# Optimization experiments

Hardware: AMD Instinct MI355X
Metric: run time of the kernel (lower is better)

The kernel has to match this reference:

```python
import math
import jax, jax.numpy as jnp
from jax import lax
import numpy as np

D_MODEL = 2048
BATCH = 4
SEQ = 4096
DEPTH = 1
DEC_BATCH = 2
DEC_SEQ = 8192

N_MEM = 256
DA_HEADS = 8
DA_DIM = 128
DA_V = 2 * DA_DIM
DA_QK_W = DA_HEADS * 2 * DA_DIM
DA_V_W = DA_HEADS * DA_V
Q_BLOCK = 128
GDN_HEADS = 16
GDN_DK = 128
GDN_DV = 128
GDN_W = GDN_HEADS * GDN_DK
GDN_CONV = 5
GDN_CHUNK = 64
XA_HEADS = 4
XA_DIM = 128
XA_W = XA_HEADS * XA_DIM
D_FF = 5632
FFN_CONV = 3
N_BRANCH = 3
EPS = 1e-6
IN_SPLITS = (DA_QK_W, DA_QK_W, DA_V_W, 3 * GDN_W, GDN_W, 4 * GDN_HEADS, XA_W, N_BRANCH * D_MODEL)
W_IN = DA_QK_W + DA_QK_W + DA_V_W + 3 * GDN_W + GDN_W + 4 * GDN_HEADS + XA_W + N_BRANCH * D_MODEL


def rmsnorm(x, g):
    xf = x.astype(jnp.float32)
    y = xf * lax.rsqrt(jnp.mean(xf * xf, axis=-1, keepdims=True) + EPS)
    return (y * g.astype(jnp.float32)).astype(x.dtype)


def l2norm(x):
    xf = x.astype(jnp.float32)
    return xf * lax.rsqrt(jnp.sum(xf * xf, axis=-1, keepdims=True) + EPS)


def centred_dwconv(x, w, b):
    K = w.shape[0]
    p = K // 2
    S = x.shape[1]
    xp = jnp.pad(x, ((0, 0), (p, p), (0, 0)))
    out = xp[:, 0:S] * w[0]
    for j in range(1, K):
        out = out + xp[:, j:j + S] * w[j]
    if b is not None:
        out = out + b
    return out


def alibi_slopes(n):
    return jnp.asarray([2.0 ** (-8.0 * (h + 1) / n) for h in range(n)], dtype=jnp.float32)


def diff_attention(q, k, v, lam, slopes):
    B, S = q.shape[0], q.shape[1]
    nb = S // Q_BLOCK
    scale = DA_DIM ** -0.5
    kpos = jnp.arange(S, dtype=jnp.float32)
    qb = q.reshape(B, nb, Q_BLOCK, DA_HEADS, 2, DA_DIM).transpose(1, 0, 2, 3, 4, 5)

    def block(args):
        qi, i = args
        s = jnp.einsum('bqhmd,bkhmd->bhmqk', qi, k, preferred_element_type=jnp.float32) * scale
        qpos = (i * Q_BLOCK + jnp.arange(Q_BLOCK)).astype(jnp.float32)
        bias = -slopes[:, None, None, None] * jnp.abs(qpos[:, None] - kpos[None, :])
        p = jax.nn.softmax(s + bias, axis=-1)
        wts = p[:, :, 0] - lam * p[:, :, 1]
        return jnp.einsum('bhqk,bkhe->bqhe', wts.astype(v.dtype), v)

    out = lax.map(block, (qb, jnp.arange(nb)))
    return out.transpose(1, 0, 2, 3, 4).reshape(B, S, DA_HEADS, DA_V)


def gated_delta_chunked(q, k, v, g, beta):
    B, S, H, DK = q.shape
    DV = v.shape[-1]
    C = GDN_CHUNK
    N = S // C
    q = q.reshape(B, N, C, H, DK).transpose(0, 1, 3, 2, 4)
    k = k.reshape(B, N, C, H, DK).transpose(0, 1, 3, 2, 4)
    v = v.reshape(B, N, C, H, DV).transpose(0, 1, 3, 2, 4)
    g = jnp.cumsum(g.reshape(B, N, C, H).transpose(0, 1, 3, 2), axis=-1)
    beta = beta.reshape(B, N, C, H).transpose(0, 1, 3, 2)
    causal = jnp.tril(jnp.ones((C, C), dtype=bool))
    strict = jnp.tril(jnp.ones((C, C), dtype=bool), -1)
    decay = jnp.exp(jnp.where(causal, g[..., :, None] - g[..., None, :], -jnp.inf))
    kb = k * beta[..., None]
    lmat = jnp.where(strict, jnp.einsum('bnhcd,bnhed->bnhce', kb, k) * decay, 0.0)
    amat = lmat + jnp.eye(C, dtype=jnp.float32)
    rhs = jnp.concatenate([v * beta[..., None], kb * jnp.exp(g)[..., None]], axis=-1)
    sol = lax.linalg.triangular_solve(amat, rhs, left_side=True, lower=True, unit_diagonal=True)
    u = sol[..., :DV]
    w = sol[..., DV:]
    qk = jnp.where(causal, jnp.einsum('bnhcd,bnhed->bnhce', q, k) * decay, 0.0)
    q_dec = q * jnp.exp(g)[..., None]
    g_last = g[..., -1]
    k_dec = k * jnp.exp(g_last[..., None] - g)[..., None]

    def step(state, xs):
        qk_i, qd_i, u_i, w_i, kd_i, gl_i = xs
        v_new = u_i - jnp.einsum('bhcd,bhde->bhce', w_i, state)
        o = jnp.einsum('bhcd,bhde->bhce', qd_i, state) + jnp.einsum('bhce,bhef->bhcf', qk_i, v_new)
        state = state * jnp.exp(gl_i)[..., None, None] + jnp.einsum('bhcd,bhce->bhde', kd_i, v_new)
        return state, o

    xs = tuple(jnp.moveaxis(t, 1, 0) for t in (qk, q_dec, u, w, k_dec, g_last))
    state0 = jnp.zeros((B, H, DK, DV), jnp.float32)
    _, o = lax.scan(step, state0, xs)
    return o.transpose(1, 0, 3, 2, 4).reshape(B, S, H, DV)


def memory_attention(q, mem_n, w_mem_kv, q_norm, k_norm):
    B, M = mem_n.shape[0], mem_n.shape[1]
    kv = mem_n @ w_mem_kv
    mk, mv = jnp.split(kv, 2, axis=-1)
    mk = rmsnorm(mk.reshape(B, M, XA_HEADS, XA_DIM), k_norm)
    mv = mv.reshape(B, M, XA_HEADS, XA_DIM)
    q = rmsnorm(q, q_norm)
    s = jnp.einsum('bshd,bmhd->bhsm', q, mk, preferred_element_type=jnp.float32) * (XA_DIM ** -0.5)
    p = jax.nn.softmax(s, axis=-1)
    o = jnp.einsum('bhsm,bmhd->bshd', p.astype(mv.dtype), mv)
    return o.reshape(q.shape[0], q.shape[1], XA_W)


def encoder_layer(x, mem, lambda_init, g_mix, g_mem, w_in, b_gate, da_q_norm, da_k_norm, da_lambda,
                  da_subln, gdn_conv_w, gdn_A_log, gdn_dt_bias, gdn_out_norm, xa_q_norm, xa_k_norm,
                  w_mem_kv, p_attn, p_gdn, p_mem, w_o, g_ffn, w_up, ffn_conv_w, ffn_conv_b, w_down):
    f32 = jnp.float32
    B, S, _ = x.shape
    h = rmsnorm(x, g_mix)
    proj = h @ w_in
    idx = [int(i) for i in np.cumsum(IN_SPLITS)[:-1]]
    da_q, da_k, da_v, gdn_qkv, gdn_z, gdn_ab, xa_q, gate_logit = jnp.split(proj, idx, axis=-1)
    gates = jax.nn.sigmoid((gate_logit + b_gate).astype(f32)).astype(x.dtype)
    gates = gates.reshape(B, S, N_BRANCH, D_MODEL)

    q = rmsnorm(da_q.reshape(B, S, DA_HEADS, 2, DA_DIM), da_q_norm)
    k = rmsnorm(da_k.reshape(B, S, DA_HEADS, 2, DA_DIM), da_k_norm)
    v = da_v.reshape(B, S, DA_HEADS, DA_V)
    lp = da_lambda.astype(f32)
    lam = jnp.exp(jnp.sum(lp[0] * lp[1])) - jnp.exp(jnp.sum(lp[2] * lp[3])) + lambda_init
    o = diff_attention(q, k, v, lam, alibi_slopes(DA_HEADS))
    a_out = (rmsnorm(o, da_subln) * (1.0 - lambda_init)).reshape(B, S, DA_V_W)

    qkv = jax.nn.silu(centred_dwconv(gdn_qkv, gdn_conv_w, None))
    gq, gk, gv = jnp.split(qkv, 3, axis=-1)
    gq = l2norm(gq.reshape(B, S, GDN_HEADS, GDN_DK)) * (GDN_DK ** -0.5)
    gk = l2norm(gk.reshape(B, S, GDN_HEADS, GDN_DK))
    gv = gv.reshape(B, S, GDN_HEADS, GDN_DV).astype(f32)
    ab = gdn_ab.astype(f32).reshape(B, S, 4, GDN_HEADS)
    beta = jax.nn.sigmoid(ab[:, :, 0:2])
    g = -jnp.exp(gdn_A_log.astype(f32)) * jax.nn.softplus(ab[:, :, 2:4] + gdn_dt_bias.astype(f32))
    o_f = gated_delta_chunked(gq, gk, gv, g[:, :, 0], beta[:, :, 0])
    o_b = jnp.flip(gated_delta_chunked(jnp.flip(gq, 1), jnp.flip(gk, 1), jnp.flip(gv, 1),
                                       jnp.flip(g[:, :, 1], 1), jnp.flip(beta[:, :, 1], 1)), 1)
    od = rmsnorm(o_f + o_b, gdn_out_norm) * jax.nn.silu(gdn_z.reshape(B, S, GDN_HEADS, GDN_DV).astype(f32))
    d_out = od.reshape(B, S, GDN_W).astype(x.dtype)

    c_out = memory_attention(xa_q.reshape(B, S, XA_HEADS, XA_DIM), rmsnorm(mem, g_mem), w_mem_kv,
                             xa_q_norm, xa_k_norm)

    merged = (gates[:, :, 0] * (a_out @ p_attn) + gates[:, :, 1] * (d_out @ p_gdn)
              + gates[:, :, 2] * (c_out @ p_mem))
    x = x + merged @ w_o

    h2 = rmsnorm(x, g_ffn)
    gt, up = jnp.split(h2 @ w_up, 2, axis=-1)
    gt = centred_dwconv(gt, ffn_conv_w, ffn_conv_b)
    x = x + (jax.nn.silu(gt) * up) @ w_down
    return x


def run_trunk(x, mem, g_mix, g_mem, w_in, b_gate, da_q_norm, da_k_norm, da_lambda, da_subln,
              gdn_conv_w, gdn_A_log, gdn_dt_bias, gdn_out_norm, xa_q_norm, xa_k_norm, w_mem_kv,
              p_attn, p_gdn, p_mem, w_o, g_ffn, w_up, ffn_conv_w, ffn_conv_b, w_down):
    for l in range(DEPTH):
        lambda_init = 0.8 - 0.6 * math.exp(-0.3 * l)
        x = encoder_layer(x, mem, lambda_init, g_mix[l], g_mem[l], w_in[l], b_gate[l], da_q_norm[l],
                          da_k_norm[l], da_lambda[l], da_subln[l], gdn_conv_w[l], gdn_A_log[l],
                          gdn_dt_bias[l], gdn_out_norm[l], xa_q_norm[l], xa_k_norm[l], w_mem_kv[l],
                          p_attn[l], p_gdn[l], p_mem[l], w_o[l], g_ffn[l], w_up[l], ffn_conv_w[l],
                          ffn_conv_b[l], w_down[l])
    return x


def setup_inputs(seed: int = 0) -> dict:
    key = jax.random.key(seed)
    ks = jax.random.split(key, 32)
    f32 = jnp.float32
    L = DEPTH

    def nrm(k, shape, scale):
        return jax.random.normal(k, shape, f32) * scale

    def gain(k, shape):
        return 1.0 + 0.01 * jax.random.normal(k, shape, f32)

    dt = jnp.exp(jax.random.uniform(ks[10], (L, 2, GDN_HEADS), f32, math.log(1e-3), math.log(1e-1)))
    return {
        'x_prompt': nrm(ks[0], (BATCH, SEQ, D_MODEL), 1.0),
        'x_sample': nrm(ks[1], (DEC_BATCH, DEC_SEQ, D_MODEL), 1.0),
        'mem_prompt': nrm(ks[2], (BATCH, N_MEM, D_MODEL), 1.0),
        'mem_sample': nrm(ks[3], (DEC_BATCH, N_MEM, D_MODEL), 1.0),
        'g_mix': gain(ks[4], (L, D_MODEL)),
        'g_mem': gain(ks[5], (L, D_MODEL)),
        'w_in': nrm(ks[6], (L, D_MODEL, W_IN), D_MODEL ** -0.5),
        'b_gate': nrm(ks[7], (L, N_BRANCH * D_MODEL), 0.01),
        'da_q_norm': gain(ks[8], (L, DA_DIM)),
        'da_k_norm': gain(ks[9], (L, DA_DIM)),
        'da_lambda': nrm(ks[11], (L, 4, DA_DIM), 0.1),
        'da_subln': gain(ks[12], (L, DA_V)),
        'gdn_conv_w': nrm(ks[13], (L, GDN_CONV, 3 * GDN_W), GDN_CONV ** -0.5),
        'gdn_A_log': jnp.log(jax.random.uniform(ks[14], (L, 2, GDN_HEADS), f32, 1.0, 16.0)),
        'gdn_dt_bias': dt + jnp.log(-jnp.expm1(-dt)),
        'gdn_out_norm': gain(ks[15], (L, GDN_DV)),
        'xa_q_norm': gain(ks[16], (L, XA_DIM)),
        'xa_k_norm': gain(ks[17], (L, XA_DIM)),
        'w_mem_kv': nrm(ks[18], (L, D_MODEL, 2 * XA_W), D_MODEL ** -0.5),
        'p_attn': nrm(ks[19], (L, DA_V_W, D_MODEL), DA_V_W ** -0.5),
        'p_gdn': nrm(ks[20], (L, GDN_W, D_MODEL), GDN_W ** -0.5),
        'p_mem': nrm(ks[21], (L, XA_W, D_MODEL), XA_W ** -0.5),
        'w_o': nrm(ks[22], (L, D_MODEL, D_MODEL), D_MODEL ** -0.5),
        'g_ffn': gain(ks[23], (L, D_MODEL)),
        'w_up': nrm(ks[24], (L, D_MODEL, 2 * D_FF), D_MODEL ** -0.5),
        'ffn_conv_w': nrm(ks[25], (L, FFN_CONV, D_FF), FFN_CONV ** -0.5),
        'ffn_conv_b': nrm(ks[26], (L, D_FF), 0.01),
        'w_down': nrm(ks[27], (L, D_FF, D_MODEL), D_FF ** -0.5),
    }


# ... rest of the reference not shown
```

## Files before the change

### kernel.hip

```cpp
#include <hip/hip_runtime.h>
#include <hip/hip_cooperative_groups.h>
#include <cstdio>
#include <cstdint>
namespace cg = cooperative_groups;

namespace pg8 {
#define PG8_LAS __attribute__((address_space(3)))
typedef unsigned short bf16_t;
typedef short bf16x8 __attribute__((ext_vector_type(8)));
typedef float f32x4 __attribute__((ext_vector_type(4)));
typedef unsigned u32x4 __attribute__((ext_vector_type(4)));
constexpr int BM = 256, BK = 64, HALF = 128, HTB = HALF * BK * 2  , STAGE_BYTES = 8 * HTB, NXCD = 8, WGM = 8;

__host__ __device__ __forceinline__ int lds_byte(int r, int c) { const int st = (r >> 4) * 2 + (c >> 5), rr = r & 15, cc = c & 31, ob = rr * 64 + cc * 2; return st * 1024 + (ob ^ (((ob >> 9) & 1) << 5)); }
__host__ __device__ __forceinline__ void stage_rc(int b, int& R, int& C) { const int st = b / 1024, sb = b % 1024, swz = sb ^ (((sb >> 9) & 1) << 5); R = (st >> 1) * 16 + swz / 64; C = (st & 1) * 32 + (swz % 64) / 2; }
__host__ __device__ __forceinline__ int perm32(int rho) { const int n = rho >> 4, i = rho & 15; return 8 * (i >> 2) + 4 * n + (i & 3); }

struct Unit { int pm, pn; };
struct Gemm { const bf16_t* A; const bf16_t* Bt; int M, N, K; };

struct StaticOrder {
    int nM, nN, nwg, G, c;
    __host__ __device__ void init(int M, int N, int G_, int c_) { nM = M / BM; nN = N / BM; nwg = nM * nN; G = G_; c = c_; }
    __host__ __device__ bool next(int i, Unit& u) const {
        const long L = (long)i * G + c; if (L >= nwg) return false;
        int wgid = (int)L; { const int q = nwg / NXCD, r = nwg % NXCD, xcd = wgid % NXCD, off = wgid / NXCD; wgid = (xcd < r ? xcd * (q + 1) : r * (q + 1) + (xcd - r) * q) + off; }
        const int nig = WGM * nN, gid = wgid / nig, fm = gid * WGM, gsz = (nM - fm) < WGM ? (nM - fm) : WGM;
        u.pm = fm + ((wgid % nig) % gsz); u.pn = (wgid % nig) / gsz; return true;
    }
    __device__ __forceinline__ void a_ready(const Unit&) const {}
    __device__ __forceinline__ void done(const Unit&) const {}
};

typedef float f32x2_cv __attribute__((ext_vector_type(2))); typedef __bf16 bf16x2_cv __attribute__((ext_vector_type(2)));
__device__ __forceinline__ unsigned cvt_pk_bf16(float lo, float hi) { f32x2_cv v = {lo, hi}; bf16x2_cv b = __builtin_convertvector(v, bf16x2_cv); return __builtin_bit_cast(unsigned, b); }
template <class F> struct EpiRow8 {
    static constexpr bool PERM = true, AFTER_DRAIN = false; F f;
    __device__ __forceinline__ void operator()(const f32x4 (&acc)[2][2][4][2], const Unit& u, int wr, int wc, int fr, int fq) const {
        const int row0 = u.pm * BM + wr * 64 + fr, col0 = u.pn * BM + wc * 32 + 8 * fq;
#pragma unroll
        for (int ai = 0; ai < 2; ++ai)
#pragma unroll
            for (int m = 0; m < 4; ++m)
#pragma unroll
                for (int bj = 0; bj < 2; ++bj) f(row0 + ai * HALF + m * 16, col0 + bj * HALF, acc[ai][bj][m][0], acc[ai][bj][m][1]);
    }
};
template <class Epi, class Sched, bool ALIGN_EPI = false, bool SP2 = false>
__device__ __forceinline__ void gemm_phase(PG8_LAS unsigned char* lds, const Gemm g, const Sched& S, const Epi& E) {
    int tid_ = threadIdx.x; asm volatile("" : "+v"(tid_));
    const int tid = tid_, wid = __builtin_amdgcn_readfirstlane(tid >> 6), lane = tid & 63, wr = wid >> 2, wc = wid & 3, fr = lane & 15, fq = lane >> 4;
    const int K = g.K, nt = K / BK;
    unsigned voffA[2], voffB[2];
#pragma unroll
    for (int i = 0; i < 2; ++i) { int R, C; stage_rc(tid * 16 + i * 8192, R, C); const int Rb = Epi::PERM ? ((R & ~31) + perm32(R & 31)) : R;
        voffA[i] = (unsigned)(R * K + C) * 2u; voffB[i] = (unsigned)(Rb * K + C) * 2u; }
    const size_t kstep = (size_t)(BK * 2);
    const size_t hstep = (size_t)HALF * K * 2;
// ... 103 lines not shown
#undef PG8_WAIT_V
#undef PG8_WAIT_L
#undef PG8_BAR
#undef PG8_SCHED
}
}

#define LAS __attribute__((address_space(3)))
typedef unsigned short bf16;
typedef short bf16x8 __attribute__((ext_vector_type(8)));
typedef short s16x4 __attribute__((ext_vector_type(4)));
typedef float f32x4 __attribute__((ext_vector_type(4)));
typedef float f32x16 __attribute__((ext_vector_type(16)));
typedef unsigned u32x4 __attribute__((ext_vector_type(4)));
typedef unsigned u32x2 __attribute__((ext_vector_type(2)));

constexpr int DM = 2048, TG = 16384, NPROJ = 12800, NP1 = 13056, NP1B = 8192, DFF = 5632;
constexpr int C_DAQ = 0, C_DAK = 2048, C_DAV = 4096, C_GDN = 6144, C_XAQ = 12288;
constexpr float EPS = 1e-6f, LOG2E = 1.4426950408889634f, QSCALE = 0.08838834764831845f * 1.4426950408889634f;
constexpr int NTHR = 512, NWV = 8;

constexpr size_t WS_CTL = 0, WS_H = 65536, WS_AB = WS_H + (size_t)TG * DM * 2, WS_MEMN = WS_AB + (size_t)TG * 64 * 4,
                 WS_MEMKV = WS_MEMN + (size_t)1024 * DM * 2, WS_COUT = WS_MEMKV + (size_t)1024 * 1024 * 2, WS_GDNB = WS_COUT + (size_t)TG * 512 * 2,
                 WS_W = WS_GDNB + (size_t)TG * DM * 2, WS_BIG = WS_W + (size_t)69206016, WS_HALO = WS_BIG + (size_t)TG * NPROJ * 2, WS_SSQ = WS_HALO + (size_t)256 * 4 * 6144 * 2, WS_SS2 = WS_SSQ + (size_t)TG * 16 * 4, WS_END = WS_SS2 + (size_t)TG * 8 * 4;
constexpr size_t W_WINA = 0, W_WMKV = (size_t)NP1 * DM * 2;
constexpr size_t W_WINB = 0, W_PA = (size_t)NP1B * DM * 2, W_PD = W_PA + (size_t)DM * DM * 2, W_PM = W_PD + (size_t)DM * DM * 2, W_WO = W_PM + (size_t)DM * 512 * 2;
constexpr size_t W_UP = 0, W_DOWN = (size_t)2 * DFF * DM * 2;
static_assert(W_WO + (size_t)DM * DM * 2 <= 69206016 && W_DOWN + (size_t)DM * DFF * 2 <= 69206016 && W_WMKV + (size_t)1024 * DM * 2 <= 69206016, "R_W");
constexpr int LDS_BYTES = 159744;

struct Params {
    const float* x[2]; const float* mem[2]; float* out[2];
    const float *g_mix, *g_mem, *w_in, *b_gate, *da_q_norm, *da_k_norm, *da_lambda, *da_subln, *gdn_conv_w, *gdn_A_log, *gdn_dt_bias, *gdn_out_norm,
                *xa_q_norm, *xa_k_norm, *w_mem_kv, *p_attn, *p_gdn, *p_mem, *w_o, *g_ffn, *w_up, *ffn_conv_w, *ffn_conv_b, *w_down;
    unsigned char* ws;
};

constexpr int LDS_TBL = 0, LDS_WQ = 256, LDS_PH = 512;
enum { T_X0, T_X1, T_MEM0, T_MEM1, T_OUT0, T_OUT1, T_GMIX, T_GMEM, T_WIN, T_BGATE, T_DAQN, T_DAKN, T_DALAM, T_DASUB, T_GCONV, T_GALOG, T_GDT, T_GON, T_XQN, T_XKN, T_WMKV, T_PA, T_PD, T_PM, T_WO, T_GFFN, T_WUP, T_FCW, T_FCB, T_WDOWN, T_WS, T_N };
__device__ __forceinline__ const float* tptr(const LAS unsigned char* lds, int i) {
    const LAS unsigned* t = (const LAS unsigned*)(lds + LDS_TBL) + 2 * i; unsigned lo = t[0], hi = t[1];
    lo = __builtin_amdgcn_readfirstlane(lo); hi = __builtin_amdgcn_readfirstlane(hi);
    return (const float*)(((unsigned long long)hi << 32) | (unsigned long long)lo);
}
__device__ __forceinline__ unsigned f2bf(float f) { return pg8::cvt_pk_bf16(f, 0.f) & 0xffffu; }
__device__ __forceinline__ unsigned pk2(float lo, float hi) { return pg8::cvt_pk_bf16(lo, hi); }
__device__ __forceinline__ float bf2f(unsigned short b) { return __builtin_bit_cast(float, (unsigned)b << 16); }
// ... 33 lines not shown
            *(u32x4*)(WT + (size_t)(row0 + n0 + n) * K + k0 + 8 * sc) = o; }
        asm volatile("s_waitcnt lgkmcnt(0)" ::: "memory");
    }
}
__device__ __forceinline__ void rms_row(const float* xrow, const float* gain, bf16* orow, int lane) {
    const f32x4* xr = (const f32x4*)xrow + lane; const f32x4* gr = (const f32x4*)gain + lane;
    f32x4 v[8]; float s = 0.f;
#pragma unroll
    for (int j = 0; j < 8; ++j) { v[j] = xr[64 * j]; s += (v[j].x * v[j].x + v[j].y * v[j].y) + (v[j].z * v[j].z + v[j].w * v[j].w); }
    const float inv = rsq_(wave_sum(s) * (1.f / DM) + EPS);
    u32x2* o8 = (u32x2*)orow + lane;
#pragma unroll
    for (int j = 0; j < 8; ++j) { const f32x4 g = gr[64 * j]; u32x2 w; w.x = pk2(v[j].x * inv * g.x, v[j].y * inv * g.y); w.y = pk2(v[j].z * inv * g.z, v[j].w * inv * g.w); o8[64 * j] = w; }
}

__device__ __forceinline__ u32x4 pack_v(f32x4 v0, f32x4 v1) { u32x4 w; w.x = pg8::cvt_pk_bf16(v0[0], v0[1]); w.y = pg8::cvt_pk_bf16(v0[2], v0[3]); w.z = pg8::cvt_pk_bf16(v1[0], v1[1]); w.w = pg8::cvt_pk_bf16(v1[2], v1[3]); return w; }
struct F_P1 { bf16* proj; float* ab;
    __device__ __forceinline__ void operator()(int row, int col, f32x4 v0, f32x4 v1) const {
        if (col < NPROJ) *(u32x4*)(proj + (size_t)row * NPROJ + col) = pack_v(v0, v1);
        else if (col < NPROJ + 64) { float* p = ab + (size_t)row * 64 + (col - NPROJ); *(f32x4*)p = v0; *(f32x4*)(p + 4) = v1; } } };
struct F_Bf16 { bf16* O; int ldc;
    __device__ __forceinline__ void operator()(int row, int col, f32x4 v0, f32x4 v1) const { *(u32x4*)(O + (size_t)row * ldc + col) = pack_v(v0, v1); } };
struct F_P1b { bf16* z; bf16* gates; const float* bg;
    __device__ __forceinline__ void operator()(int row, int col, f32x4 v0, f32x4 v1) const {
        if (col < DM) *(u32x4*)(z + (size_t)row * DM + col) = pack_v(v0, v1);
        else { const int c2 = col - DM; const f32x4 b0 = *(const f32x4*)(bg + c2), b1 = *(const f32x4*)(bg + c2 + 4);
#pragma unroll
            for (int e = 0; e < 4; ++e) { v0[e] = sigmoidf_(v0[e] + b0[e]); v1[e] = sigmoidf_(v1[e] + b1[e]); }
            *(u32x4*)(gates + (size_t)row * 6144 + c2) = pack_v(v0, v1); } } };
struct F_Merge { const bf16* gates; bf16* merged; int first;
    __device__ __forceinline__ void operator()(int row, int col, f32x4 v0, f32x4 v1) const {
        float g[8]; unpack8(*(const u32x4*)(gates + (size_t)row * 6144 + col), g);
        float r[8];
#pragma unroll
        for (int e = 0; e < 4; ++e) { r[e] = g[e] * v0[e]; r[4 + e] = g[4 + e] * v1[e]; }
        bf16* mp = merged + (size_t)row * DM + col;
        if (!first) { float pv[8]; unpack8(*(const u32x4*)mp, pv);
#pragma unroll
            for (int e = 0; e < 8; ++e) r[e] += pv[e]; }
        *(u32x4*)mp = pack8(r); } };
struct F_Wo { const float* x; float* out;
    __device__ __forceinline__ void operator()(int row, int col, f32x4 v0, f32x4 v1) const {
        const size_t o = (size_t)row * DM + col; *(f32x4*)(out + o) = *(const f32x4*)(x + o) + v0; *(f32x4*)(out + o + 4) = *(const f32x4*)(x + o + 4) + v1; } };
struct F_Up { bf16* gt; bf16* up;
    __device__ __forceinline__ void operator()(int row, int col, f32x4 v0, f32x4 v1) const {
        if (col < DFF) *(u32x4*)(gt + (size_t)row * DFF + col) = pack_v(v0, v1); else *(u32x4*)(up + (size_t)row * DFF + (col - DFF)) = pack_v(v0, v1); } };
struct F_Down { float* out;
    __device__ __forceinline__ void operator()(int row, int col, f32x4 v0, f32x4 v1) const {
        const size_t o = (size_t)row * DM + col; *(f32x4*)(out + o) = *(const f32x4*)(out + o) + v0; *(f32x4*)(out + o + 4) = *(const f32x4*)(out + o + 4) + v1; } };

struct EpiP1 {
    static constexpr bool PERM = true, AFTER_DRAIN = false;
    bf16* proj; float* ab; const float* gq; const float* gk; const float* gx; LAS float* exch; bf16* halo;
    __device__ __forceinline__ void operator()(const pg8::f32x4 (&acc)[2][2][4][2], const pg8::Unit& u, int wr, int wc, int fr, int fq) const {
        const int colt = u.pn * 256, row0 = u.pm * 256 + wr * 64 + fr, col0 = colt + wc * 32 + 8 * fq;
        const bool normed = (colt < C_DAV) || (colt >= C_XAQ && colt < NPROJ);
        if (normed) {
#pragma unroll
            for (int ai = 0; ai < 2; ++ai)
#pragma unroll
                for (int m = 0; m < 4; ++m)
#pragma unroll
                    for (int bj = 0; bj < 2; ++bj) { const pg8::f32x4 a = acc[ai][bj][m][0], b = acc[ai][bj][m][1];
                        float s = (a[0] * a[0] + a[1] * a[1]) + (a[2] * a[2] + a[3] * a[3]) + (b[0] * b[0] + b[1] * b[1]) + (b[2] * b[2] + b[3] * b[3]);
                        s += __shfl_xor(s, 16); s += __shfl_xor(s, 32);
                        if (fq == 0) exch[((ai * 128 + wr * 64 + m * 16 + fr) * 2 + bj) * 4 + wc] = s; }
            asm volatile("s_waitcnt lgkmcnt(0)" ::: "memory"); __builtin_amdgcn_s_barrier(); asm volatile("" ::: "memory");
            const float scale = (colt >= C_DAK && colt < C_DAV) ? 1.f : QSCALE; const int go = wc * 32 + 8 * fq;
            f32x4 g0, g1;
            if (colt < C_DAK) { g0 = *(const f32x4*)(gq + go); g1 = *(const f32x4*)(gq + go + 4); }
            else if (colt < C_DAV) { g0 = *(const f32x4*)(gk + go); g1 = *(const f32x4*)(gk + go + 4); }
            else { g0 = *(const f32x4*)(gx + go); g1 = *(const f32x4*)(gx + go + 4); }
// ... 34 lines not shown
#pragma unroll
                for (int m = 0; m < 4; ++m)
#pragma unroll
                    for (int bj = 0; bj < 2; ++bj) { const pg8::f32x4 a = acc[ai][bj][m][0], b = acc[ai][bj][m][1];
                        float s = (a[0] * a[0] + a[1] * a[1]) + (a[2] * a[2] + a[3] * a[3]) + (b[0] * b[0] + b[1] * b[1]) + (b[2] * b[2] + b[3] * b[3]);
                        s += __shfl_xor(s, 16); s += __shfl_xor(s, 32);
                        if (fq == 0) exch[((ai * 128 + wr * 64 + m * 16 + fr) * 2 + bj) * 4 + wc] = s; }
            asm volatile("s_waitcnt lgkmcnt(0)" ::: "memory"); __builtin_amdgcn_s_barrier(); asm volatile("" ::: "memory");
        }
        const int go = wc * 32 + 8 * fq; const f32x4 g0 = *(const f32x4*)(gk + go), g1 = *(const f32x4*)(gk + go + 4);
#pragma unroll
        for (int ai = 0; ai < 2; ++ai)
#pragma unroll
            for (int m = 0; m < 4; ++m)
#pragma unroll
                for (int bj = 0; bj < 2; ++bj) { pg8::f32x4 a = acc[ai][bj][m][0], b = acc[ai][bj][m][1];
                    if (normed) { const f32x4 t = *(const LAS f32x4*)(exch + ((ai * 128 + wr * 64 + m * 16 + fr) * 2 + bj) * 4);
                        const float inv = rsq_(((t[0] + t[1]) + (t[2] + t[3])) * (1.f / 128.f) + EPS);
#pragma unroll
                        for (int e = 0; e < 4; ++e) { a[e] *= inv * g0[e]; b[e] *= inv * g1[e]; } }
                    *(u32x4*)(O + (size_t)(row0 + ai * 128 + m * 16) * 1024 + col0 + bj * 128) = pack_v(a, b); }
    }
};
struct EpiWo {
    static constexpr bool PERM = true, AFTER_DRAIN = false;
    const float* x; float* out; bf16* a2; const float* gffn; float* ss; LAS float* exch;
    __device__ __forceinline__ void operator()(const pg8::f32x4 (&acc)[2][2][4][2], const pg8::Unit& u, int wr, int wc, int fr, int fq) const {
        const int row0 = u.pm * 256 + wr * 64 + fr, col0 = u.pn * 256 + wc * 32 + 8 * fq;
        f32x4 g[2][2];
#pragma unroll
        for (int bj = 0; bj < 2; ++bj) { g[bj][0] = *(const f32x4*)(gffn + col0 + bj * 128); g[bj][1] = *(const f32x4*)(gffn + col0 + bj * 128 + 4); }
#pragma unroll
        for (int ai = 0; ai < 2; ++ai)
#pragma unroll
            for (int m = 0; m < 4; ++m) { float s = 0.f;
#pragma unroll
                for (int bj = 0; bj < 2; ++bj) { const size_t o = (size_t)(row0 + ai * 128 + m * 16) * DM + col0 + bj * 128;
                    const f32x4 a = *(const f32x4*)(x + o) + acc[ai][bj][m][0], b = *(const f32x4*)(x + o + 4) + acc[ai][bj][m][1];
                    *(f32x4*)(out + o) = a; *(f32x4*)(out + o + 4) = b;
                    s += (a[0] * a[0] + a[1] * a[1]) + (a[2] * a[2] + a[3] * a[3]) + (b[0] * b[0] + b[1] * b[1]) + (b[2] * b[2] + b[3] * b[3]);
                    *(u32x4*)(a2 + o) = pack_v(a * g[bj][0], b * g[bj][1]); }
                s += __shfl_xor(s, 16); s += __shfl_xor(s, 32);
                if (fq == 0) exch[(ai * 128 + wr * 64 + m * 16 + fr) * 4 + wc] = s; }
        asm volatile("s_waitcnt lgkmcnt(0)" ::: "memory"); __builtin_amdgcn_s_barrier(); asm volatile("" ::: "memory");
        const int t = wr * 256 + wc * 64 + fq * 16 + fr;
        if (t < 256) { const f32x4 p = *(const LAS f32x4*)(exch + t * 4); ss[(size_t)(u.pm * 256 + t) * 8 + u.pn] = (p[0] + p[1]) + (p[2] + p[3]); }
    }
};
struct F_UpN { bf16* gt; bf16* up; const float* ss;
    __device__ __forceinline__ void operator()(int row, int col, f32x4 v0, f32x4 v1) const {
        const f32x4 p0 = *(const f32x4*)(ss + (size_t)row * 8), p1 = *(const f32x4*)(ss + (size_t)row * 8 + 4);
        const float rinv = rsq_((((p0[0] + p0[1]) + (p0[2] + p0[3])) + ((p1[0] + p1[1]) + (p1[2] + p1[3]))) * (1.f / DM) + EPS);
        v0 = v0 * rinv; v1 = v1 * rinv;
        if (col < DFF) *(u32x4*)(gt + (size_t)row * DFF + col) = pack_v(v0, v1); else *(u32x4*)(up + (size_t)row * DFF + (col - DFF)) = pack_v(v0, v1); } };
template <class F> __device__ __forceinline__ void run_gemm(LAS unsigned char* lds, const bf16* A, const bf16* Bt, int M, int N, int K, const F& f) {
    pg8::Gemm g{A, Bt, M, N, K}; pg8::StaticOrder S; S.init(M, N, (int)gridDim.x, (int)blockIdx.x);
    pg8::EpiRow8<F> E{f};
#ifndef NO_GEMM
    pg8::gemm_phase<pg8::EpiRow8<F>, pg8::StaticOrder, true, true>(lds, g, S, E);
#endif
}

namespace att {
constexpr int D = 128, NW = 8, QBLK = 32, KVBLK = 64;
constexpr int SHM_V = KVBLK * D * 2, SHM_K = KVBLK * D * 2, SHM_ATTN = 2 * SHM_V + 2 * SHM_K + NW * 64 * 4;
constexpr int OFF_STASH = SHM_ATTN, OFF_SSQ = OFF_STASH + 65536, ATT_LDS = OFF_SSQ + 1024;
constexpr float THR2 = 11.5f;
#define KSWZ(row, colB) ((row) * 256 + ((colB) ^ (((row) & 7) << 4)))
#define SBAR() __builtin_amdgcn_sched_barrier(0)
__device__ __forceinline__ int crow(int r, int hi) { return (r & 3) + 8 * (r >> 2) + 4 * hi; }
__device__ __forceinline__ unsigned cvtpk(float lo, float hi) { return pg8::cvt_pk_bf16(lo, hi); }

template <bool ALIBI>
__device__ __forceinline__ void partialSM(f32x16& p0, f32x16& p1, float& m_reg, float& mn, float& alpha, float dq, float slope2, int mode) {
  float b0 = 0.f, b1 = 0.f;
  if (ALIBI) {
    if (mode != 0) {
      const float sl = mode > 0 ? slope2 : -slope2;
#pragma unroll
      for (int r = 0; r < 16; ++r) { const float c = (float)((r & 3) + 8 * (r >> 2)); p0[r] = fmaf(sl, c, p0[r]); p1[r] = fmaf(sl, c, p1[r]); }
      b0 = -sl * dq; b1 = -sl * (dq - 32.f);
    } else {
// ... 590 lines not shown
        t[T_GFFN] = (unsigned long long)P.g_ffn;
        t[T_WUP] = (unsigned long long)P.w_up;
        t[T_FCW] = (unsigned long long)P.ffn_conv_w;
        t[T_FCB] = (unsigned long long)P.ffn_conv_b;
        t[T_WDOWN] = (unsigned long long)P.w_down;
        t[T_WS] = (unsigned long long)P.ws;
    }
    if (threadIdx.x == 0) { ((LAS unsigned*)(lds + 272))[0] = 0u; ((LAS unsigned*)(lds + 272))[1] = 0u; }
    __syncthreads();
#define TP(i) tptr(lds, i)
    const XcdBarrier xbar = xcd_barrier_post((unsigned*)(P.ws + WS_CTL) + 1024, (volatile LAS unsigned*)(lds + 272));
#define GSYNC() xcd_barrier(xbar)
#define WSB ((unsigned char*)TP(T_WS))
#define H ((bf16*)(WSB + WS_H))
#define AB ((float*)(WSB + WS_AB))
#define MEMN ((bf16*)(WSB + WS_MEMN))
#define MEMKV ((bf16*)(WSB + WS_MEMKV))
#define COUT ((bf16*)(WSB + WS_COUT))
#define GDNB ((bf16*)(WSB + WS_GDNB))
#define RW (WSB + WS_W)
#define PROJ ((bf16*)(WSB + WS_BIG))
#define HALO ((bf16*)(WSB + WS_HALO))
#define SSQ ((float*)(WSB + WS_SSQ))
#define SS2 ((float*)(WSB + WS_SS2))
#define H2 ((bf16*)(WSB + WS_GDNB))
#define ZB ((bf16*)(WSB + WS_BIG))
#define GATES (ZB + (size_t)TG * DM)
#define GT ((bf16*)(WSB + WS_BIG))
#define UP (GT + (size_t)TG * DFF)
#define WDN ((bf16*)(WSB + WS_BIG + (size_t)369098752))
#define PHASE_IDS() int tq = threadIdx.x; asm volatile("" : "+v"(tq));   \
    const int tid = tq, lane = tid & 63, wave = __builtin_amdgcn_readfirstlane(tid >> 6), gw = blockIdx.x * NWV + wave; \
    LAS float* scr = (LAS float*)(lds + LDS_PH + wave * 16896); (void)lane; (void)gw; (void)scr; (void)tid
#pragma unroll 1
    for (int g = 0; g < 2; ++g) {
        const int B = g ? 2 : 4, S = g ? 8192 : 4096, NMEM = B * 256;

#define X (TP(T_X0 + g))
#define OUT ((float*)TP(T_OUT0 + g))
#define MEMX (TP(T_MEM0 + g))
#define GDNF ((bf16*)OUT)
#define AOUT (GDNF + (size_t)TG * DM)
        p0_phase(lds, g, NGW);
        GSYNC();
        if (gridDim.x == 0x7fffffffu) grid.sync();
#ifndef GEMM_REPS
#define GEMM_REPS 1
#endif
// ... 52 lines not shown
                {}
            }
            if (rep == 0) {
                constexpr int NSL = 128;
                for (;;) {
                    __syncthreads();
                    if (tid == 0) wq[0] = atomicAdd((unsigned*)(WSB + WS_CTL) + 64 * g + 32, 1u);
                    __syncthreads();
                    const int sl = (int)wq[0];
                    if (sl >= NSL) break;
                    const int gw = sl * NWV + wave; const int NGW = NSL * NWV;
                    transpose_job(TP(T_WIN), 21056, 12288, 2048, DM, (bf16*)(RW + W_WINB), 0, scr, gw, NGW, lane);
                    transpose_job(TP(T_WIN), 21056, 14912, 6144, DM, (bf16*)(RW + W_WINB), 2048, scr, gw, NGW, lane);
                    transpose_job(TP(T_PA), DM, 0, DM, DM, (bf16*)(RW + W_PA), 0, scr, gw, NGW, lane);
                    transpose_job(TP(T_PD), DM, 0, DM, DM, (bf16*)(RW + W_PD), 0, scr, gw, NGW, lane);
                    transpose_job(TP(T_PM), DM, 0, DM, 512, (bf16*)(RW + W_PM), 0, scr, gw, NGW, lane);
                    transpose_job(TP(T_WO), DM, 0, DM, DM, (bf16*)(RW + W_WO), 0, scr, gw, NGW, lane);
                }
            }
            if (rep + 1 < P3_REPS) GSYNC();
        }
        GSYNC();
        for (int rp = 0; rp < GEMM_REPS; ++rp)
        run_gemm(lds + LDS_PH, H, (const bf16*)(RW + W_WINB), TG, NP1B, DM, F_P1b{ZB, GATES, TP(T_BGATE)});
        GSYNC();
        {
            PHASE_IDS();
            const int l16 = lane & 15, sub = lane >> 4; const float* gon = TP(T_GON);
            { bf16* gf = GDNF; const bf16* gb = GDNB; const bf16* zb = ZB;
              for (int it0 = gw; it0 < TG * 4; it0 += 4 * NGW) {
                size_t off[4]; u32x4 ra[4], rb[4], rz[4];
#pragma unroll
                for (int u = 0; u < 4; ++u) { const int it = it0 + u * NGW, row = it >> 2, hd = (it & 3) * 4 + sub; off[u] = (size_t)row * DM + hd * 128 + l16 * 8;
                    ra[u] = *(const u32x4*)(gf + off[u]); rb[u] = *(const u32x4*)(gb + off[u]); rz[u] = *(const u32x4*)(zb + off[u]); }
#pragma unroll
                for (int u = 0; u < 4; ++u) { float a[8], b[8], z[8]; unpack8(ra[u], a); unpack8(rb[u], b); unpack8(rz[u], z);
                    float ss = 0.f;
#pragma unroll
                    for (int e = 0; e < 8; ++e) { a[e] += b[e]; ss += a[e] * a[e]; }
                    ss += __shfl_xor(ss, 1); ss += __shfl_xor(ss, 2); ss += __shfl_xor(ss, 4); ss += __shfl_xor(ss, 8);
                    const float inv = rsq_(ss * (1.f / 128.f) + EPS);
#pragma unroll
                    for (int e = 0; e < 8; ++e) a[e] = a[e] * inv * gon[l16 * 8 + e] * (z[e] * sigmoidf_(z[e]));
                    *(u32x4*)(gf + off[u]) = pack8(a); } } }
        }
        {
            PHASE_IDS();
            const int l32 = lane & 31, sub = lane >> 5; const float* subln = TP(T_DASUB);
            { bf16* ao = AOUT; const float* sq = SSQ; const f32x4 g0 = *(const f32x4*)(subln + l32 * 8), g1 = *(const f32x4*)(subln + l32 * 8 + 4);
              for (int it0 = gw; it0 < TG * 4; it0 += 8 * NGW) {
                bf16* ap[8]; u32x4 ra[8]; float t0[8], t1[8];
#pragma unroll
                for (int u = 0; u < 8; ++u) { const int it = it0 + u * NGW, row = it >> 2, hd = (it & 3) * 2 + sub; ap[u] = ao + (size_t)row * DM + hd * 256 + l32 * 8;
                    ra[u] = *(const u32x4*)ap[u]; t0[u] = sq[(size_t)row * 16 + hd * 2]; t1[u] = sq[(size_t)row * 16 + hd * 2 + 1]; }
#pragma unroll
                for (int u = 0; u < 8; ++u) { float a[8]; unpack8(ra[u], a);
                    const float rinv = (rsq_((t0[u] + t1[u]) * (1.f / 256.f) + EPS)) * 0.8f;
#pragma unroll
                    for (int e = 0; e < 4; ++e) { a[e] *= rinv * g0[e]; a[4 + e] *= rinv * g1[e]; }
                    *(u32x4*)ap[u] = pack8(a); } } }
        }
        GSYNC();
        for (int rp = 0; rp < GEMM_REPS; ++rp) {
        run_gemm(lds + LDS_PH, AOUT, (const bf16*)(RW + W_PA), TG, DM, DM, F_Merge{GATES, H, 1});
        run_gemm(lds + LDS_PH, GDNF, (const bf16*)(RW + W_PD), TG, DM, DM, F_Merge{GATES + DM, H, 0});
        run_gemm(lds + LDS_PH, COUT, (const bf16*)(RW + W_PM), TG, DM, 512, F_Merge{GATES + 2 * DM, H, 0}); }
        GSYNC();
        for (int rp = 0; rp < GEMM_REPS; ++rp)
        { pg8::Gemm gm{H, (const bf16*)(RW + W_WO), TG, DM, DM}; pg8::StaticOrder So; So.init(TG, DM, (int)gridDim.x, (int)blockIdx.x);
          EpiWo Ep{X, OUT, H2, TP(T_GFFN), SS2, (LAS float*)(lds + LDS_PH + 131072)};
          pg8::gemm_phase<EpiWo, pg8::StaticOrder, true, true>(lds + LDS_PH, gm, So, Ep); }
        GSYNC();
        {
            PHASE_IDS();
            transpose_job(TP(T_WUP), 2 * DFF, 0, 2 * DFF, DM, (bf16*)(RW + W_UP), 0, scr, gw, NGW, lane);
            transpose_job(TP(T_WDOWN), DM, 0, DM, DFF, WDN, 0, scr, gw, NGW, lane);
        }
        GSYNC();
        for (int rp = 0; rp < GEMM_REPS; ++rp)
        run_gemm(lds + LDS_PH, H2, (const bf16*)(RW + W_UP), TG, 2 * DFF, DM, F_UpN{GT, UP, SS2});
        GSYNC();
        {
            PHASE_IDS();
            const int ncg = DFF / 8;
            const float* fcw = TP(T_FCW); const float* fcb = TP(T_FCB); const bf16* gt = GT; bf16* up = UP;
            for (int it = blockIdx.x * NTHR + tid; it < (TG / 8) * ncg; it += gridDim.x * NTHR) { const int run = it / ncg, c0 = (it - run * ncg) * 8, row0 = run * 8, t0 = row0 & (S - 1);
                u32x4 g[10], uu[8];
                const u32x4 zero4 = (u32x4){0u, 0u, 0u, 0u};
#pragma unroll
                for (int r = 0; r < 10; ++r) { const int tt = t0 + r - 1; g[r] = (tt >= 0 && tt < S) ? *(const u32x4*)(gt + (size_t)(row0 + r - 1) * DFF + c0) : zero4; }
#pragma unroll
                for (int r = 0; r < 8; ++r) uu[r] = *(const u32x4*)(up + (size_t)(row0 + r) * DFF + c0);
                f32x4 w[3][2];
#pragma unroll
                for (int j = 0; j < 3; ++j) { w[j][0] = *(const f32x4*)(fcw + j * DFF + c0); w[j][1] = *(const f32x4*)(fcw + j * DFF + c0 + 4); }
                const f32x4 b0 = *(const f32x4*)(fcb + c0), b1 = *(const f32x4*)(fcb + c0 + 4);
#pragma unroll
                for (int r = 0; r < 8; ++r) { float acc[8], u[8], xv[8];
#pragma unroll
                    for (int e = 0; e < 4; ++e) { acc[e] = b0[e]; acc[4 + e] = b1[e]; }
#pragma unroll
                    for (int j = 0; j < 3; ++j) { unpack8(g[r + j], xv);
#pragma unroll
                        for (int e = 0; e < 4; ++e) { acc[e] = fmaf(w[j][0][e], xv[e], acc[e]); acc[4 + e] = fmaf(w[j][1][e], xv[4 + e], acc[4 + e]); } }
                    unpack8(uu[r], u);
#pragma unroll
                    for (int e = 0; e < 8; ++e) u[e] *= acc[e] * sigmoidf_(acc[e]);
                    *(u32x4*)(up + (size_t)(row0 + r) * DFF + c0) = pack8(u); } }
        }
        GSYNC();
        run_gemm(lds + LDS_PH, UP, (const bf16*)WDN, TG, DM, DFF, F_Down{OUT});
        GSYNC();
    }
}

extern "C" void kernel_launch(void* const* d_in, const int* in_sizes, int n_in, void* d_out, int out_size, void* d_ws, size_t ws_size, hipStream_t stream) {
    static int grid_blocks = 0;
    if (grid_blocks == 0) {
        if (n_in != 28 || ws_size < WS_END || out_size != 2 * TG * DM) { fprintf(stderr, "kernel_launch: unexpected shapes: n_in %d out %d ws %zu (need %zu)\n", n_in, out_size, ws_size, (size_t)WS_END); grid_blocks = -1; return; }
        int dev = 0, cus = 0, per_cu = 0;
        hipGetDevice(&dev); hipDeviceGetAttribute(&cus, hipDeviceAttributeMultiprocessorCount, dev);
        if (hipFuncSetAttribute((const void*)hybrid_fwd, hipFuncAttributeMaxDynamicSharedMemorySize, LDS_BYTES) != hipSuccess) { fprintf(stderr, "kernel_launch: hipFuncSetAttribute failed\n"); grid_blocks = -1; return; }
        if (hipOccupancyMaxActiveBlocksPerMultiprocessor(&per_cu, (const void*)hybrid_fwd, NTHR, LDS_BYTES) != hipSuccess || per_cu < 1) { fprintf(stderr, "kernel_launch: occupancy query gave %d\n", per_cu); per_cu = 1; }
        (void)hipGetLastError();
        grid_blocks = cus * 1;
        fprintf(stderr, "kernel_launch: grid %d (cus %d, per_cu %d), ws %zu need %zu\n", grid_blocks, cus, per_cu, ws_size, (size_t)WS_END);
    }
    if (grid_blocks < 0) return;
    hipMemsetAsync((char*)d_ws + WS_CTL, 0, 65536, stream);
    Params p{};
    const float* const* in = (const float* const*)d_in;
    p.x[0] = in[0]; p.x[1] = in[1]; p.mem[0] = in[2]; p.mem[1] = in[3]; p.out[0] = (float*)d_out; p.out[1] = (float*)d_out + (size_t)TG * DM;
    p.g_mix = in[4]; p.g_mem = in[5]; p.w_in = in[6]; p.b_gate = in[7]; p.da_q_norm = in[8]; p.da_k_norm = in[9]; p.da_lambda = in[10]; p.da_subln = in[11];
    p.gdn_conv_w = in[12]; p.gdn_A_log = in[13]; p.gdn_dt_bias = in[14]; p.gdn_out_norm = in[15]; p.xa_q_norm = in[16]; p.xa_k_norm = in[17]; p.w_mem_kv = in[18];
// ... 7 lines not shown
```

Before: 9.333 ms.

## Batch epilogue loads ahead of stores and unfuse FFN RMSNorm from w_o GEMM

Adds an epilogue variant that issues all global loads for a half-tile (bias, gates, residual) before doing any math or stores, so load latency overlaps across fragments. Most GEMM epilogues (P1b, merge, w_o, down) switch to it. It also removes the fused RMSNorm/sum-of-squares exchange from the w_o epilogue and the deferred rinv scaling in the up GEMM, and replaces them with a separate rms_row pass in the transpose phase. This trades a fused epilogue for an extra read/write pass over the activations, and the batched loads raise register pressure.

After: 9.260 ms. About the same (-0.8%).

```diff
diff --git a/kernel.hip b/kernel.hip
--- a/kernel.hip
+++ b/kernel.hip
@@ -34,6 +34,22 @@
 
 typedef float f32x2_cv __attribute__((ext_vector_type(2))); typedef __bf16 bf16x2_cv __attribute__((ext_vector_type(2)));
 __device__ __forceinline__ unsigned cvt_pk_bf16(float lo, float hi) { f32x2_cv v = {lo, hi}; bf16x2_cv b = __builtin_convertvector(v, bf16x2_cv); return __builtin_bit_cast(unsigned, b); }
+template <class F> struct EpiRow8L {
+    static constexpr bool PERM = true, AFTER_DRAIN = false; F f;
+    __device__ __forceinline__ void operator()(const f32x4 (&acc)[2][2][4][2], const Unit& u, int wr, int wc, int fr, int fq) const {
+        const int row0 = u.pm * BM + wr * 64 + fr, col0 = u.pn * BM + wc * 32 + 8 * fq;
+#pragma unroll
+        for (int ai = 0; ai < 2; ++ai) { typename F::Ctx c[4][2];
+#pragma unroll
+            for (int m = 0; m < 4; ++m)
+#pragma unroll
+                for (int bj = 0; bj < 2; ++bj) c[m][bj] = f.load(row0 + ai * HALF + m * 16, col0 + bj * HALF);
+#pragma unroll
+            for (int m = 0; m < 4; ++m)
+#pragma unroll
+                for (int bj = 0; bj < 2; ++bj) f.apply(c[m][bj], row0 + ai * HALF + m * 16, col0 + bj * HALF, acc[ai][bj][m][0], acc[ai][bj][m][1]); }
+    }
+};
 template <class F> struct EpiRow8 {
     static constexpr bool PERM = true, AFTER_DRAIN = false; F f;
     __device__ __forceinline__ void operator()(const f32x4 (&acc)[2][2][4][2], const Unit& u, int wr, int wc, int fr, int fq) const {
@@ -183,7 +199,7 @@
 
 constexpr size_t WS_CTL = 0, WS_H = 65536, WS_AB = WS_H + (size_t)TG * DM * 2, WS_MEMN = WS_AB + (size_t)TG * 64 * 4,
                  WS_MEMKV = WS_MEMN + (size_t)1024 * DM * 2, WS_COUT = WS_MEMKV + (size_t)1024 * 1024 * 2, WS_GDNB = WS_COUT + (size_t)TG * 512 * 2,
-                 WS_W = WS_GDNB + (size_t)TG * DM * 2, WS_BIG = WS_W + (size_t)69206016, WS_HALO = WS_BIG + (size_t)TG * NPROJ * 2, WS_SSQ = WS_HALO + (size_t)256 * 4 * 6144 * 2, WS_SS2 = WS_SSQ + (size_t)TG * 16 * 4, WS_END = WS_SS2 + (size_t)TG * 8 * 4;
+                 WS_W = WS_GDNB + (size_t)TG * DM * 2, WS_BIG = WS_W + (size_t)69206016, WS_HALO = WS_BIG + (size_t)TG * NPROJ * 2, WS_SSQ = WS_HALO + (size_t)256 * 4 * 6144 * 2, WS_END = WS_SSQ + (size_t)TG * 16 * 4;
 constexpr size_t W_WINA = 0, W_WMKV = (size_t)NP1 * DM * 2;
 constexpr size_t W_WINB = 0, W_PA = (size_t)NP1B * DM * 2, W_PD = W_PA + (size_t)DM * DM * 2, W_PM = W_PD + (size_t)DM * DM * 2, W_WO = W_PM + (size_t)DM * 512 * 2;
 constexpr size_t W_UP = 0, W_DOWN = (size_t)2 * DFF * DM * 2;
@@ -263,32 +279,35 @@
 struct F_Bf16 { bf16* O; int ldc;
     __device__ __forceinline__ void operator()(int row, int col, f32x4 v0, f32x4 v1) const { *(u32x4*)(O + (size_t)row * ldc + col) = pack_v(v0, v1); } };
 struct F_P1b { bf16* z; bf16* gates; const float* bg;
-    __device__ __forceinline__ void operator()(int row, int col, f32x4 v0, f32x4 v1) const {
+    struct Ctx { f32x4 b0, b1; };
+    __device__ __forceinline__ Ctx load(int row, int col) const { Ctx c; const int c2 = col < DM ? 0 : col - DM; c.b0 = *(const f32x4*)(bg + c2); c.b1 = *(const f32x4*)(bg + c2 + 4); return c; }
+    __device__ __forceinline__ void apply(const Ctx& c, int row, int col, f32x4 v0, f32x4 v1) const {
         if (col < DM) *(u32x4*)(z + (size_t)row * DM + col) = pack_v(v0, v1);
-        else { const int c2 = col - DM; const f32x4 b0 = *(const f32x4*)(bg + c2), b1 = *(const f32x4*)(bg + c2 + 4);
-#pragma unroll
-            for (int e = 0; e < 4; ++e) { v0[e] = sigmoidf_(v0[e] + b0[e]); v1[e] = sigmoidf_(v1[e] + b1[e]); }
+        else { const int c2 = col - DM;
+#pragma unroll
+            for (int e = 0; e < 4; ++e) { v0[e] = sigmoidf_(v0[e] + c.b0[e]); v1[e] = sigmoidf_(v1[e] + c.b1[e]); }
             *(u32x4*)(gates + (size_t)row * 6144 + c2) = pack_v(v0, v1); } } };
 struct F_Merge { const bf16* gates; bf16* merged; int first;
-    __device__ __forceinline__ void operator()(int row, int col, f32x4 v0, f32x4 v1) const {
-        float g[8]; unpack8(*(const u32x4*)(gates + (size_t)row * 6144 + col), g);
-        float r[8];
-#pragma unroll
-        for (int e = 0; e < 4; ++e) { r[e] = g[e] * v0[e]; r[4 + e] = g[4 + e] * v1[e]; }
-        bf16* mp = merged + (size_t)row * DM + col;
-        if (!first) { float pv[8]; unpack8(*(const u32x4*)mp, pv);
-#pragma unroll
-            for (int e = 0; e < 8; ++e) r[e] += pv[e]; }
-        *(u32x4*)mp = pack8(r); } };
+    struct Ctx { u32x4 g, p; };
+    __device__ __forceinline__ Ctx load(int row, int col) const { Ctx c; c.g = *(const u32x4*)(gates + (size_t)row * 6144 + col); c.p = first ? (u32x4){0u, 0u, 0u, 0u} : *(const u32x4*)(merged + (size_t)row * DM + col); return c; }
+    __device__ __forceinline__ void apply(const Ctx& c, int row, int col, f32x4 v0, f32x4 v1) const {
+        float g[8], pv[8], r[8]; unpack8(c.g, g); unpack8(c.p, pv);
+#pragma unroll
+        for (int e = 0; e < 4; ++e) { r[e] = fmaf(g[e], v0[e], pv[e]); r[4 + e] = fmaf(g[4 + e], v1[e], pv[4 + e]); }
+        *(u32x4*)(merged + (size_t)row * DM + col) = pack8(r); } };
 struct F_Wo { const float* x; float* out;
-    __device__ __forceinline__ void operator()(int row, int col, f32x4 v0, f32x4 v1) const {
-        const size_t o = (size_t)row * DM + col; *(f32x4*)(out + o) = *(const f32x4*)(x + o) + v0; *(f32x4*)(out + o + 4) = *(const f32x4*)(x + o + 4) + v1; } };
+    struct Ctx { f32x4 a, b; };
+    __device__ __forceinline__ Ctx load(int row, int col) const { Ctx c; const size_t o = (size_t)row * DM + col; c.a = *(const f32x4*)(x + o); c.b = *(const f32x4*)(x + o + 4); return c; }
+    __device__ __forceinline__ void apply(const Ctx& c, int row, int col, f32x4 v0, f32x4 v1) const {
+        const size_t o = (size_t)row * DM + col; *(f32x4*)(out + o) = c.a + v0; *(f32x4*)(out + o + 4) = c.b + v1; } };
 struct F_Up { bf16* gt; bf16* up;
     __device__ __forceinline__ void operator()(int row, int col, f32x4 v0, f32x4 v1) const {
         if (col < DFF) *(u32x4*)(gt + (size_t)row * DFF + col) = pack_v(v0, v1); else *(u32x4*)(up + (size_t)row * DFF + (col - DFF)) = pack_v(v0, v1); } };
 struct F_Down { float* out;
-    __device__ __forceinline__ void operator()(int row, int col, f32x4 v0, f32x4 v1) const {
-        const size_t o = (size_t)row * DM + col; *(f32x4*)(out + o) = *(const f32x4*)(out + o) + v0; *(f32x4*)(out + o + 4) = *(const f32x4*)(out + o + 4) + v1; } };
+    struct Ctx { f32x4 a, b; };
+    __device__ __forceinline__ Ctx load(int row, int col) const { Ctx c; const size_t o = (size_t)row * DM + col; c.a = *(const f32x4*)(out + o); c.b = *(const f32x4*)(out + o + 4); return c; }
+    __device__ __forceinline__ void apply(const Ctx& c, int row, int col, f32x4 v0, f32x4 v1) const {
+        const size_t o = (size_t)row * DM + col; *(f32x4*)(out + o) = c.a + v0; *(f32x4*)(out + o + 4) = c.b + v1; } };
 
 struct EpiP1 {
     static constexpr bool PERM = true, AFTER_DRAIN = false;
@@ -369,42 +388,18 @@
                     *(u32x4*)(O + (size_t)(row0 + ai * 128 + m * 16) * 1024 + col0 + bj * 128) = pack_v(a, b); }
     }
 };
-struct EpiWo {
-    static constexpr bool PERM = true, AFTER_DRAIN = false;
-    const float* x; float* out; bf16* a2; const float* gffn; float* ss; LAS float* exch;
-    __device__ __forceinline__ void operator()(const pg8::f32x4 (&acc)[2][2][4][2], const pg8::Unit& u, int wr, int wc, int fr, int fq) const {
-        const int row0 = u.pm * 256 + wr * 64 + fr, col0 = u.pn * 256 + wc * 32 + 8 * fq;
-        f32x4 g[2][2];
-#pragma unroll
-        for (int bj = 0; bj < 2; ++bj) { g[bj][0] = *(const f32x4*)(gffn + col0 + bj * 128); g[bj][1] = *(const f32x4*)(gffn + col0 + bj * 128 + 4); }
-#pragma unroll
-        for (int ai = 0; ai < 2; ++ai)
-#pragma unroll
-            for (int m = 0; m < 4; ++m) { float s = 0.f;
-#pragma unroll
-                for (int bj = 0; bj < 2; ++bj) { const size_t o = (size_t)(row0 + ai * 128 + m * 16) * DM + col0 + bj * 128;
-                    const f32x4 a = *(const f32x4*)(x + o) + acc[ai][bj][m][0], b = *(const f32x4*)(x + o + 4) + acc[ai][bj][m][1];
-                    *(f32x4*)(out + o) = a; *(f32x4*)(out + o + 4) = b;
-                    s += (a[0] * a[0] + a[1] * a[1]) + (a[2] * a[2] + a[3] * a[3]) + (b[0] * b[0] + b[1] * b[1]) + (b[2] * b[2] + b[3] * b[3]);
-                    *(u32x4*)(a2 + o) = pack_v(a * g[bj][0], b * g[bj][1]); }
-                s += __shfl_xor(s, 16); s += __shfl_xor(s, 32);
-                if (fq == 0) exch[(ai * 128 + wr * 64 + m * 16 + fr) * 4 + wc] = s; }
-        asm volatile("s_waitcnt lgkmcnt(0)" ::: "memory"); __builtin_amdgcn_s_barrier(); asm volatile("" ::: "memory");
-        const int t = wr * 256 + wc * 64 + fq * 16 + fr;
-        if (t < 256) { const f32x4 p = *(const LAS f32x4*)(exch + t * 4); ss[(size_t)(u.pm * 256 + t) * 8 + u.pn] = (p[0] + p[1]) + (p[2] + p[3]); }
-    }
-};
-struct F_UpN { bf16* gt; bf16* up; const float* ss;
-    __device__ __forceinline__ void operator()(int row, int col, f32x4 v0, f32x4 v1) const {
-        const f32x4 p0 = *(const f32x4*)(ss + (size_t)row * 8), p1 = *(const f32x4*)(ss + (size_t)row * 8 + 4);
-        const float rinv = rsq_((((p0[0] + p0[1]) + (p0[2] + p0[3])) + ((p1[0] + p1[1]) + (p1[2] + p1[3]))) * (1.f / DM) + EPS);
-        v0 = v0 * rinv; v1 = v1 * rinv;
-        if (col < DFF) *(u32x4*)(gt + (size_t)row * DFF + col) = pack_v(v0, v1); else *(u32x4*)(up + (size_t)row * DFF + (col - DFF)) = pack_v(v0, v1); } };
 template <class F> __device__ __forceinline__ void run_gemm(LAS unsigned char* lds, const bf16* A, const bf16* Bt, int M, int N, int K, const F& f) {
     pg8::Gemm g{A, Bt, M, N, K}; pg8::StaticOrder S; S.init(M, N, (int)gridDim.x, (int)blockIdx.x);
     pg8::EpiRow8<F> E{f};
 #ifndef NO_GEMM
     pg8::gemm_phase<pg8::EpiRow8<F>, pg8::StaticOrder, true, true>(lds, g, S, E);
+#endif
+}
+template <class F> __device__ __forceinline__ void run_gemm_l(LAS unsigned char* lds, const bf16* A, const bf16* Bt, int M, int N, int K, const F& f) {
+    pg8::Gemm g{A, Bt, M, N, K}; pg8::StaticOrder S; S.init(M, N, (int)gridDim.x, (int)blockIdx.x);
+    pg8::EpiRow8L<F> E{f};
+#ifndef NO_GEMM
+    pg8::gemm_phase<pg8::EpiRow8L<F>, pg8::StaticOrder, true, true>(lds, g, S, E);
 #endif
 }
 
@@ -1041,8 +1036,6 @@
 #define PROJ ((bf16*)(WSB + WS_BIG))
 #define HALO ((bf16*)(WSB + WS_HALO))
 #define SSQ ((float*)(WSB + WS_SSQ))
-#define SS2 ((float*)(WSB + WS_SS2))
-#define H2 ((bf16*)(WSB + WS_GDNB))
 #define ZB ((bf16*)(WSB + WS_BIG))
 #define GATES (ZB + (size_t)TG * DM)
 #define GT ((bf16*)(WSB + WS_BIG))
@@ -1141,7 +1134,7 @@
         }
         GSYNC();
         for (int rp = 0; rp < GEMM_REPS; ++rp)
-        run_gemm(lds + LDS_PH, H, (const bf16*)(RW + W_WINB), TG, NP1B, DM, F_P1b{ZB, GATES, TP(T_BGATE)});
+        run_gemm_l(lds + LDS_PH, H, (const bf16*)(RW + W_WINB), TG, NP1B, DM, F_P1b{ZB, GATES, TP(T_BGATE)});
         GSYNC();
         {
             PHASE_IDS();
@@ -1181,23 +1174,22 @@
         }
         GSYNC();
         for (int rp = 0; rp < GEMM_REPS; ++rp) {
-        run_gemm(lds + LDS_PH, AOUT, (const bf16*)(RW + W_PA), TG, DM, DM, F_Merge{GATES, H, 1});
-        run_gemm(lds + LDS_PH, GDNF, (const bf16*)(RW + W_PD), TG, DM, DM, F_Merge{GATES + DM, H, 0});
-        run_gemm(lds + LDS_PH, COUT, (const bf16*)(RW + W_PM), TG, DM, 512, F_Merge{GATES + 2 * DM, H, 0}); }
+        run_gemm_l(lds + LDS_PH, AOUT, (const bf16*)(RW + W_PA), TG, DM, DM, F_Merge{GATES, H, 1});
+        run_gemm_l(lds + LDS_PH, GDNF, (const bf16*)(RW + W_PD), TG, DM, DM, F_Merge{GATES + DM, H, 0});
+        run_gemm_l(lds + LDS_PH, COUT, (const bf16*)(RW + W_PM), TG, DM, 512, F_Merge{GATES + 2 * DM, H, 0}); }
         GSYNC();
         for (int rp = 0; rp < GEMM_REPS; ++rp)
-        { pg8::Gemm gm{H, (const bf16*)(RW + W_WO), TG, DM, DM}; pg8::StaticOrder So; So.init(TG, DM, (int)gridDim.x, (int)blockIdx.x);
-          EpiWo Ep{X, OUT, H2, TP(T_GFFN), SS2, (LAS float*)(lds + LDS_PH + 131072)};
-          pg8::gemm_phase<EpiWo, pg8::StaticOrder, true, true>(lds + LDS_PH, gm, So, Ep); }
+        run_gemm_l(lds + LDS_PH, H, (const bf16*)(RW + W_WO), TG, DM, DM, F_Wo{X, OUT});
         GSYNC();
         {
             PHASE_IDS();
+            for (int m = gw; m < TG; m += NGW) rms_row(OUT + (size_t)m * DM, TP(T_GFFN), H + (size_t)m * DM, lane);
             transpose_job(TP(T_WUP), 2 * DFF, 0, 2 * DFF, DM, (bf16*)(RW + W_UP), 0, scr, gw, NGW, lane);
             transpose_job(TP(T_WDOWN), DM, 0, DM, DFF, WDN, 0, scr, gw, NGW, lane);
         }
         GSYNC();
         for (int rp = 0; rp < GEMM_REPS; ++rp)
-        run_gemm(lds + LDS_PH, H2, (const bf16*)(RW + W_UP), TG, 2 * DFF, DM, F_UpN{GT, UP, SS2});
+        run_gemm(lds + LDS_PH, H, (const bf16*)(RW + W_UP), TG, 2 * DFF, DM, F_Up{GT, UP});
         GSYNC();
         {
             PHASE_IDS();
@@ -1228,7 +1220,7 @@
                     *(u32x4*)(up + (size_t)(row0 + r) * DFF + c0) = pack8(u); } }
         }
         GSYNC();
-        run_gemm(lds + LDS_PH, UP, (const bf16*)WDN, TG, DM, DFF, F_Down{OUT});
+        run_gemm_l(lds + LDS_PH, UP, (const bf16*)WDN, TG, DM, DFF, F_Down{OUT});
         GSYNC();
     }
 }
```
